# Kernel tuning notes

Hardware: AMD Instinct MI355X
Metric: run time of the kernel (lower is better)

Reference implementation:

```python
import jax, jax.numpy as jnp
from jax import lax
import numpy as np

D_MODEL = 1024
BATCH = 4
SEQ = 4096
DEPTH = 4
DEC_BATCH = 128
DEC_SEQ = 8
PAST_LEN = 8192

HEAD_DIM = 64
N_HEADS = 8
N_KV_HEADS = 2
GQA_GROUP = N_HEADS // N_KV_HEADS
D_ATTN = N_HEADS * HEAD_DIM
D_KV = N_KV_HEADS * HEAD_DIM
WINDOW = 128
BLOCK = 128
D_CONV = D_MODEL // 2
CONV_WIDTH = 31
POOL_WINDOWS = (2, 4, 8, 16)
N_POOL_GROUPS = len(POOL_WINDOWS)
POOL_GROUP_DIM = D_MODEL // N_POOL_GROUPS
POOL_BUF = max(POOL_WINDOWS) - 1
D_FF = -(-(8 * D_MODEL) // (3 * 256)) * 256
N_EVEN = (DEPTH + 1) // 2
N_ODD = DEPTH // 2
D_IN_EVEN = 2 * D_CONV + D_ATTN + 2 * D_KV
RMS_EPS = 1e-6
LN_EPS = 1e-5
NEG_INF = -1e30


def _rmsnorm(x, g):
    xf = x.astype(jnp.float32)
    y = xf * lax.rsqrt(jnp.mean(xf * xf, axis=-1, keepdims=True) + RMS_EPS)
    return (y * g.astype(jnp.float32)).astype(x.dtype)


def _layernorm(x, g, b):
    xf = x.astype(jnp.float32)
    mu = jnp.mean(xf, axis=-1, keepdims=True)
    var = jnp.mean(jnp.square(xf - mu), axis=-1, keepdims=True)
    y = (xf - mu) * lax.rsqrt(var + LN_EPS)
    return (y * g.astype(jnp.float32) + b.astype(jnp.float32)).astype(x.dtype)


def _alibi_slopes():
    return jnp.asarray(np.array([2.0 ** (-8.0 * (h + 1) / N_HEADS) for h in range(N_HEADS)], dtype=np.float32))


def _sink_attend(q, k, v, dist, valid, sinks):
    s = jnp.einsum('...qkgd,...skd->...kgqs', q, k).astype(jnp.float32) * (HEAD_DIM ** -0.5)
    slopes = _alibi_slopes().reshape(N_KV_HEADS, GQA_GROUP, 1, 1)
    s = s - slopes * dist.astype(jnp.float32)[..., None, None, :, :]
    s = jnp.where(valid[..., None, None, :, :], s, NEG_INF)
    sink = sinks.astype(jnp.float32).reshape(N_KV_HEADS, GQA_GROUP, 1, 1)
    m = jnp.maximum(jnp.max(s, axis=-1, keepdims=True), sink)
    p = jnp.exp(s - m)
    denom = jnp.sum(p, axis=-1, keepdims=True) + jnp.exp(sink - m)
    probs = (p / denom).astype(v.dtype)
    return jnp.einsum('...kgqs,...skd->...qkgd', probs, v)


def _swa_prompt(q, k, v, sinks):
    n, t = q.shape[0], q.shape[1]
    nb = t // BLOCK
    qb = q.reshape(n, nb, BLOCK, N_KV_HEADS, GQA_GROUP, HEAD_DIM)
    kb = k.reshape(n, nb, BLOCK, N_KV_HEADS, HEAD_DIM)
    vb = v.reshape(n, nb, BLOCK, N_KV_HEADS, HEAD_DIM)
    pad = ((0, 0), (1, 0), (0, 0), (0, 0), (0, 0))
    kk = jnp.concatenate([jnp.pad(kb, pad)[:, :-1], kb], axis=2)
    vv = jnp.concatenate([jnp.pad(vb, pad)[:, :-1], vb], axis=2)
    i = jnp.arange(BLOCK)[:, None]
    j = jnp.arange(2 * BLOCK)[None, :]
    dist = BLOCK + i - j
    blk = jnp.arange(nb)[:, None, None]
    valid = (dist >= 0) & (dist < WINDOW) & ((blk > 0) | (j >= BLOCK))
    out = _sink_attend(qb, kk, vv, dist, valid, sinks)
    keep = min(WINDOW, t)
    return out.reshape(n, t, D_ATTN), k[:, -keep:], v[:, -keep:]


def _swa_sample(q, k, v, k_buf, v_buf, sinks):
    n, t = q.shape[0], q.shape[1]
    buf_len = k_buf.shape[1]
    kk = jnp.concatenate([k_buf.astype(k.dtype), k], axis=1)
    vv = jnp.concatenate([v_buf.astype(v.dtype), v], axis=1)
    dist = buf_len + jnp.arange(t)[:, None] - jnp.arange(buf_len + t)[None, :]
    valid = (dist >= 0) & (dist < WINDOW)
    out = _sink_attend(q, kk, vv, dist, valid, sinks)
    return out.reshape(n, t, D_ATTN), kk[:, -buf_len:], vv[:, -buf_len:]


def _conformer_conv(u, buf, w_dw, b_dw, g, b):
    a, gate = jnp.split(u, 2, axis=-1)
    glu = a * jax.nn.sigmoid(gate)
    ext = jnp.concatenate([buf.astype(glu.dtype), glu], axis=1)
    y = lax.conv_general_dilated(ext, w_dw.astype(ext.dtype)[:, None, :], window_strides=(1,), padding='VALID',
                                 dimension_numbers=('NWC', 'WIO', 'NWC'), feature_group_count=D_CONV)
    y = y + b_dw.astype(y.dtype)
    y = jax.nn.silu(_layernorm(y, g, b))
    return y, ext[:, -(CONV_WIDTH - 1):]


def _even_layer(x, conv_buf, k_buf, v_buf, norm_g, w_in, q_norm, k_norm, sinks, w_dw, b_dw, cn_g, cn_b, w_out):
    n, t, _ = x.shape
    xn = _rmsnorm(x, norm_g)
    u = xn @ w_in
    o_q = 2 * D_CONV
    o_k = o_q + D_ATTN
    o_v = o_k + D_KV
    q = _rmsnorm(u[..., o_q:o_k].reshape(n, t, N_KV_HEADS, GQA_GROUP, HEAD_DIM), q_norm)
    k = _rmsnorm(u[..., o_k:o_v].reshape(n, t, N_KV_HEADS, HEAD_DIM), k_norm)
    v = u[..., o_v:].reshape(n, t, N_KV_HEADS, HEAD_DIM)
    conv_out, new_conv = _conformer_conv(u[..., :o_q], conv_buf, w_dw, b_dw, cn_g, cn_b)
    if k_buf is None:
        attn, new_k, new_v = _swa_prompt(q, k, v, sinks)
    else:
        attn, new_k, new_v = _swa_sample(q, k, v, k_buf, v_buf, sinks)
    y = jnp.concatenate([conv_out, attn.astype(conv_out.dtype)], axis=-1) @ w_out
    return x + y, new_conv, new_k, new_v


def _pool_mixer(xn, buf, pos0, w_pool, pool_scale):
    n, t, _ = xn.shape
    ext = jnp.concatenate([buf.astype(xn.dtype), xn], axis=1)
    cs = jnp.pad(jnp.cumsum(ext.astype(jnp.float32), axis=1), ((0, 0), (1, 0), (0, 0)))
    pos = pos0 + jnp.arange(t)
    xf = xn.astype(jnp.float32)
    groups = []
    for g, w in enumerate(POOL_WINDOWS):
        c0, c1 = g * POOL_GROUP_DIM, (g + 1) * POOL_GROUP_DIM
        hi = cs[:, POOL_BUF + 1:POOL_BUF + 1 + t, c0:c1]
        lo = cs[:, POOL_BUF + 1 - w:POOL_BUF + 1 - w + t, c0:c1]
        cnt = jnp.minimum(w, pos + 1).astype(jnp.float32)[:, None]
        groups.append((hi - lo) / cnt - xf[..., c0:c1])
    d = jnp.stack(groups, axis=2).astype(xn.dtype)
    y = jnp.einsum('btgc,gcd->btgd', d, w_pool).reshape(n, t, D_MODEL)
    return y * pool_scale.astype(y.dtype), ext[:, -POOL_BUF:]


def _odd_layer(x, pool_buf, pos0, norm_g, w_pool, pool_scale):
    y, new_buf = _pool_mixer(_rmsnorm(x, norm_g), pool_buf, pos0, w_pool, pool_scale)
    return x + y, new_buf


def _swiglu_ffn(x, g, w_gate, w_up, w_down):
    h = _rmsnorm(x, g)
    return x + (jax.nn.silu(h @ w_gate) * (h @ w_up)) @ w_down


def _trunk(x, conv_bufs, k_bufs, v_bufs, pool_bufs, pos0, norm_mix, norm_ffn, w_in, q_norm, k_norm, sinks,
           w_dw, b_dw, conv_norm_g, conv_norm_b, w_out, w_pool, pool_scale, w_gate, w_up, w_down):
    new_conv, new_k, new_v, new_pool = [], [], [], []
    for layer in range(DEPTH):
        i = layer // 2
        if layer % 2 == 0:
            kb = None if k_bufs is None else k_bufs[i]
            vb = None if v_bufs is None else v_bufs[i]
            x, c, kk, vv = _even_layer(x, conv_bufs[i], kb, vb, norm_mix[layer], w_in[i], q_norm[i], k_norm[i],
                                       sinks[i], w_dw[i], b_dw[i], conv_norm_g[i], conv_norm_b[i], w_out[i])
            new_conv.append(c)
            new_k.append(kk)
            new_v.append(vv)
        else:
            x, pb = _odd_layer(x, pool_bufs[i], pos0, norm_mix[layer], w_pool[i], pool_scale[i])
            new_pool.append(pb)
        x = _swiglu_ffn(x, norm_ffn[layer], w_gate[layer], w_up[layer], w_down[layer])
    return x, jnp.stack(new_conv), jnp.stack(new_k), jnp.stack(new_v), jnp.stack(new_pool)


def setup_inputs(seed: int = 0) -> dict:
    key = jax.random.key(seed)
    ks = jax.random.split(key, 24)
    f32 = jnp.float32

    def nrm(k, shape, scale):
        return jax.random.normal(k, shape, f32) * scale

    win_buf = min(WINDOW, PAST_LEN)
    return {
        'x_prompt': nrm(ks[0], (BATCH, SEQ, D_MODEL), 1.0),
        'x_sample': nrm(ks[1], (DEC_BATCH, DEC_SEQ, D_MODEL), 1.0),
        'cache_conv': nrm(ks[2], (N_EVEN, DEC_BATCH, CONV_WIDTH - 1, D_CONV), 0.5),
        'cache_k': nrm(ks[3], (N_EVEN, DEC_BATCH, win_buf, N_KV_HEADS, HEAD_DIM), 1.0),
        'cache_v': nrm(ks[4], (N_EVEN, DEC_BATCH, win_buf, N_KV_HEADS, HEAD_DIM), 1.0),
        'state_pool': nrm(ks[5], (N_ODD, DEC_BATCH, POOL_BUF, D_MODEL), 1.0),
        'norm_mix': 1.0 + nrm(ks[6], (DEPTH, D_MODEL), 0.02),
        'norm_ffn': 1.0 + nrm(ks[7], (DEPTH, D_MODEL), 0.02),
        'w_in': nrm(ks[8], (N_EVEN, D_MODEL, D_IN_EVEN), D_MODEL ** -0.5),
        'q_norm': 1.0 + nrm(ks[9], (N_EVEN, HEAD_DIM), 0.02),
        'k_norm': 1.0 + nrm(ks[10], (N_EVEN, HEAD_DIM), 0.02),
        'sinks': nrm(ks[11], (N_EVEN, N_HEADS), 0.5),
        'w_dw': nrm(ks[12], (N_EVEN, CONV_WIDTH, D_CONV), CONV_WIDTH ** -0.5),
        'b_dw': nrm(ks[13], (N_EVEN, D_CONV), 0.02),
        'conv_norm_g': 1.0 + nrm(ks[14], (N_EVEN, D_CONV), 0.02),
        'conv_norm_b': nrm(ks[15], (N_EVEN, D_CONV), 0.02),
        'w_out': nrm(ks[16], (N_EVEN, D_CONV + D_ATTN, D_MODEL), (D_CONV + D_ATTN) ** -0.5),
        'w_pool': nrm(ks[17], (N_ODD, N_POOL_GROUPS, POOL_GROUP_DIM, POOL_GROUP_DIM), POOL_GROUP_DIM ** -0.5),
        'pool_scale': 1.0 + nrm(ks[18], (N_ODD, D_MODEL), 0.02),
        'w_gate': nrm(ks[19], (DEPTH, D_MODEL, D_FF), D_MODEL ** -0.5),
        'w_up': nrm(ks[20], (DEPTH, D_MODEL, D_FF), D_MODEL ** -0.5),
        'w_down': nrm(ks[21], (DEPTH, D_FF, D_MODEL), D_FF ** -0.5),
    }


def reference(x_prompt, x_sample, cache_conv, cache_k, cache_v, state_pool, norm_mix, norm_ffn, w_in, q_norm,
              k_norm, sinks, w_dw, b_dw, conv_norm_g, conv_norm_b, w_out, w_pool, pool_scale, w_gate, w_up, w_down):
    n_p = x_prompt.shape[0]
    zero_conv = jnp.zeros((n_p, CONV_WIDTH - 1, D_CONV), x_prompt.dtype)
    zero_pool = jnp.zeros((n_p, POOL_BUF, D_MODEL), x_prompt.dtype)
    y_prompt, conv_p, k_p, v_p, pool_p = _trunk(
        x_prompt, [zero_conv] * N_EVEN, None, None, [zero_pool] * N_ODD, 0,
        norm_mix, norm_ffn, w_in, q_norm, k_norm, sinks, w_dw, b_dw, conv_norm_g, conv_norm_b, w_out,
        w_pool, pool_scale, w_gate, w_up, w_down)
    y_sample, conv_s, k_s, v_s, pool_s = _trunk(
        x_sample, cache_conv, cache_k, cache_v, state_pool, PAST_LEN,
        norm_mix, norm_ffn, w_in, q_norm, k_norm, sinks, w_dw, b_dw, conv_norm_g, conv_norm_b, w_out,
        w_pool, pool_scale, w_gate, w_up, w_down)
    return (y_prompt, y_sample, conv_p, k_p, v_p, pool_p, conv_s, k_s, v_s, pool_s)
```

## Files before the change

### kernel.hip

```cpp
#include <hip/hip_runtime.h>
#include <hip/hip_cooperative_groups.h>
#include <cstdio>
namespace cg = cooperative_groups;

#define LAS __attribute__((address_space(3)))
#ifndef DUP_PREP
#define DUP_PREP 0
#define DUP_IN 0
#define DUP_MIX 0
#define DUP_POOL1 0
#define DUP_GU 0
#define DUP_SYNC 0
#define DUP_DN 0
#endif
#ifndef X_GIN
#define X_GIN 1
#define X_GOUT 1
#define X_GPOOL 1
#define X_GGU 1
#define X_GDN 1
#endif
typedef unsigned short bf16_t;
typedef short bf16x8 __attribute__((ext_vector_type(8)));
typedef float f32x4 __attribute__((ext_vector_type(4)));
// ... 428 lines not shown
    f32x4 S = (f32x4){0.f, 0.f, 0.f, 0.f};
#pragma unroll
    for (int j = 0; j < W - 1; ++j) S += xr[j];
#pragma unroll
    for (int tt = 0; tt < TT; ++tt) {
        S += xr[tt + W - 1]; if (tt > 0) S -= xr[tt - 1];
        const int t = t0 + tt, cnt = (t + 1 < W) ? (t + 1) : W;
        const f32x4 cur = xr[tt + W - 1], d = S * __builtin_amdgcn_rcpf((float)cnt) - cur;
        u32x2 wv; wv.x = cvt_pk_bf16(d[0], d[1]); wv.y = cvt_pk_bf16(d[2], d[3]);
        *(u32x2*)(dgp + (size_t)tt * 256) = wv;
        if (t >= 4081) *(f32x4*)(outp_seq + (size_t)(t - 4081) * DM) = cur;
    }
}
template <int W>
__device__ __forceinline__ void pool_sample_strip(const bf16_t* X, const ssq_t* ssq, int row0, int c, f32x4 gm, const float* state_seq, bf16_t* dgp, float* outs_seq) {
    constexpr int TT = 8, NR = TT + W - 1;
    f32x4 xr[NR];
    { const float* stp = state_seq + (size_t)(15 - (W - 1)) * DM; asm volatile("" : "+v"(stp));
#pragma unroll
      for (int j = 0; j < W - 1; ++j) xr[j] = *(const f32x4*)(stp + (size_t)j * DM); }
    { const bf16_t* xp = X + (size_t)row0 * DM + c; asm volatile("" : "+v"(xp));
      const ssq_t* sp = ssq + row0;
#pragma unroll
      for (int j = 0; j < TT; ++j) { const float rs = ssq_rs(sp[j]); xr[W - 1 + j] = ld_bf4(xp + (size_t)j * DM) * rs * gm; } }
    f32x4 S = (f32x4){0.f, 0.f, 0.f, 0.f};
#pragma unroll
    for (int j = 0; j < W - 1; ++j) S += xr[j];
#pragma unroll
    for (int tt = 0; tt < TT; ++tt) {
        S += xr[tt + W - 1]; if (tt > 0) S -= xr[tt - 1];
        const f32x4 cur = xr[tt + W - 1], d = S * (1.0f / (float)W) - cur;
        u32x2 wv; wv.x = cvt_pk_bf16(d[0], d[1]); wv.y = cvt_pk_bf16(d[2], d[3]);
        *(u32x2*)(dgp + (size_t)tt * 256) = wv;
        *(f32x4*)(outs_seq + (size_t)(7 + tt) * DM) = cur;
    }
}
__device__ __forceinline__ void pool1_phase(const Params& p, int l, const ssq_t* ssq) {
    int tid = threadIdx.x; asm volatile("" : "+v"(tid));
    const int G = gridDim.x, bid = blockIdx.x, i = l >> 1;
    const bf16_t* X = (const bf16_t*)(p.ws + WS_XB); bf16_t* DG = (bf16_t*)(p.ws + WS_DG);
    const int cq = tid & 255, c = cq * 4, half = tid >> 8, g = __builtin_amdgcn_readfirstlane(cq >> 6);
    const f32x4 gm = *(const f32x4*)(p.in[I_NMIX] + l * DM + c);
    const float* spool = p.in[I_SPOOL] + (size_t)i * 128 * 15 * DM;
    float* outp = p.out + O_POOLP + (size_t)i * 4 * 15 * DM; float* outs = p.out + O_POOLS + (size_t)i * 128 * 15 * DM;
    for (int u = bid; u < MT / 32; u += G) {
        if (u < MP / 32) {
            const int row0 = u * 32 + half * 16, t0 = row0 & 4095, b = row0 >> 12;
            bf16_t* dgp = DG + ((size_t)g * MT + row0) * 256 + (c - 256 * g); float* op = outp + (size_t)b * 15 * DM + c;
            if (g == 0) pool_prompt_strip<2>(X, ssq, row0, t0, c, gm, dgp, op);
            else if (g == 1) pool_prompt_strip<4>(X, ssq, row0, t0, c, gm, dgp, op);
            else if (g == 2) pool_prompt_strip<8>(X, ssq, row0, t0, c, gm, dgp, op);
            else pool_prompt_strip<16>(X, ssq, row0, t0, c, gm, dgp, op);
        } else {
            const int s0 = (u - MP / 32) * 4;
#pragma unroll 1
            for (int q = 0; q < 2; ++q) {
                const int s = s0 + half * 2 + q, row0 = MP + s * 8;
                bf16_t* dgp = DG + ((size_t)g * MT + row0) * 256 + (c - 256 * g); float* op = outs + (size_t)s * 15 * DM + c; const float* st = spool + (size_t)s * 15 * DM + c;
                if (g == 0) pool_sample_strip<2>(X, ssq, row0, c, gm, st, dgp, op);
                else if (g == 1) pool_sample_strip<4>(X, ssq, row0, c, gm, st, dgp, op);
                else if (g == 2) pool_sample_strip<8>(X, ssq, row0, c, gm, st, dgp, op);
                else pool_sample_strip<16>(X, ssq, row0, c, gm, st, dgp, op);
            }
            for (int idx = tid; idx < 4 * 7 * 256; idx += 512) { const int c4 = (idx & 255) * 4, rr = (idx >> 8) % 7, sl = idx / (7 * 256);
                *(f32x4*)(outs + ((size_t)(s0 + sl) * 15 + rr) * DM + c4) = *(const f32x4*)(spool + ((size_t)(s0 + sl) * 15 + 8 + rr) * DM + c4); }
        }
    }
}

constexpr int KS_STRIDE = 72, VT_STRIDE = 264;

__device__ __forceinline__ void attn_item(const LAS bf16_t* Ks, const LAS bf16_t* Vt, int tile0, int r0, bool first, bool qvalid,
                                          const bf16_t* qptr, const float* qn, float slope, float sink, bf16_t* optr, int fr, int fq) {
    u32x4 raw0 = (u32x4){0u, 0u, 0u, 0u}, raw1 = raw0;
    if (qvalid) { raw0 = *(const u32x4*)(qptr); raw1 = *(const u32x4*)(qptr + 32); }
    float qf[16];
#pragma unroll
    for (int j = 0; j < 4; ++j) { qf[2 * j] = bflo(raw0[j]); qf[2 * j + 1] = bfhi(raw0[j]); qf[8 + 2 * j] = bflo(raw1[j]); qf[8 + 2 * j + 1] = bfhi(raw1[j]); }
    float ss = 0.f;
#pragma unroll
    for (int j = 0; j < 16; ++j) ss += qf[j] * qf[j];
    ss += __shfl_xor(ss, 16); ss += __shfl_xor(ss, 32);
    const float rq = rsqrtf(ss * (1.0f / 64.0f) + RMS_EPS) * 0.125f;
    bf16x8 q0, q1;
    {
        const f32x4 n0 = *(const f32x4*)(qn + fq * 8), n1 = *(const f32x4*)(qn + fq * 8 + 4), n2 = *(const f32x4*)(qn + 32 + fq * 8), n3 = *(const f32x4*)(qn + 32 + fq * 8 + 4);
        u32x4 a, b;
        a.x = cvt_pk_bf16(qf[0] * rq * n0[0], qf[1] * rq * n0[1]); a.y = cvt_pk_bf16(qf[2] * rq * n0[2], qf[3] * rq * n0[3]);
        a.z = cvt_pk_bf16(qf[4] * rq * n1[0], qf[5] * rq * n1[1]); a.w = cvt_pk_bf16(qf[6] * rq * n1[2], qf[7] * rq * n1[3]);
        b.x = cvt_pk_bf16(qf[8] * rq * n2[0], qf[9] * rq * n2[1]); b.y = cvt_pk_bf16(qf[10] * rq * n2[2], qf[11] * rq * n2[3]);
        b.z = cvt_pk_bf16(qf[12] * rq * n3[0], qf[13] * rq * n3[1]); b.w = cvt_pk_bf16(qf[14] * rq * n3[2], qf[15] * rq * n3[3]);
        q0 = __builtin_bit_cast(bf16x8, a); q1 = __builtin_bit_cast(bf16x8, b);
    }
    f32x4 s[9];
#pragma unroll
    for (int T = 0; T < 9; ++T) {
        const LAS bf16_t* kp = Ks + ((tile0 + T) * 16 + fr) * KS_STRIDE + fq * 8;
        const bf16x8 a0 = *(const LAS bf16x8*)(kp), a1 = *(const LAS bf16x8*)(kp + 32);
        f32x4 z = (f32x4){0.f, 0.f, 0.f, 0.f};
        z = __builtin_amdgcn_mfma_f32_16x16x32_bf16(a0, q0, z, 0, 0, 0);
        s[T] = __builtin_amdgcn_mfma_f32_16x16x32_bf16(a1, q1, z, 0, 0, 0);
    }
    __builtin_amdgcn_sched_barrier(0);
    int qi = r0 + fr; asm volatile("" : "+v"(qi));
    const int lim = first ? qi + 1 : 128;
    float mx = sink;
#pragma unroll
    for (int T = 0; T < 9; ++T)
#pragma unroll
        for (int j = 0; j < 4; ++j) {
            const int jk = (tile0 + T) * 16 + 4 * fq + j, dist = 128 + qi - jk;
            const bool valid = (unsigned)dist < (unsigned)lim;
            const float v = valid ? (s[T][j] - slope * (float)dist) : -1e30f;
            s[T][j] = v; mx = fmaxf(mx, v);
        }
    mx = fmaxf(mx, __shfl_xor(mx, 16)); mx = fmaxf(mx, __shfl_xor(mx, 32));
    float sum = 0.f;
#pragma unroll
    for (int T = 0; T < 9; ++T)
#pragma unroll
        for (int j = 0; j < 4; ++j) { const float e = __expf(s[T][j] - mx); s[T][j] = e; sum += e; }
    sum += __shfl_xor(sum, 16); sum += __shfl_xor(sum, 32);
    sum += __expf(sink - mx);
    const float inv = 1.0f / sum;
    __builtin_amdgcn_sched_barrier(0);
    f32x4 o[4];
#pragma unroll
    for (int dt = 0; dt < 4; ++dt) o[dt] = (f32x4){0.f, 0.f, 0.f, 0.f};
#pragma unroll
    for (int pp = 0; pp < 5; ++pp) {
        const int T0 = 2 * pp, T1 = (pp < 4) ? 2 * pp + 1 : 8;
        u32x4 pw;
        pw.x = cvt_pk_bf16(s[T0][0] * inv, s[T0][1] * inv); pw.y = cvt_pk_bf16(s[T0][2] * inv, s[T0][3] * inv);
        if (pp < 4) { pw.z = cvt_pk_bf16(s[T1][0] * inv, s[T1][1] * inv); pw.w = cvt_pk_bf16(s[T1][2] * inv, s[T1][3] * inv); } else { pw.z = 0u; pw.w = 0u; }
        const bf16x8 pf = __builtin_bit_cast(bf16x8, pw);
#pragma unroll
        for (int dt = 0; dt < 4; ++dt) {
            const LAS bf16_t* vp = Vt + (dt * 16 + fr) * VT_STRIDE + 4 * fq;
            const u32x2 v0 = *(const LAS u32x2*)(vp + (tile0 + T0) * 16), v1 = *(const LAS u32x2*)(vp + (tile0 + T1) * 16);
            u32x4 vw; vw.x = v0.x; vw.y = v0.y; vw.z = v1.x; vw.w = v1.y;
            o[dt] = __builtin_amdgcn_mfma_f32_16x16x32_bf16(__builtin_bit_cast(bf16x8, vw), pf, o[dt], 0, 0, 0);
        }
    }
    if (qvalid) {
#pragma unroll
        for (int dt = 0; dt < 4; ++dt) { u32x2 w; w.x = cvt_pk_bf16(o[dt][0], o[dt][1]); w.y = cvt_pk_bf16(o[dt][2], o[dt][3]); *(u32x2*)(optr + dt * 16) = w; }
    }
}

__device__ __forceinline__ void mixer_phase(const Params& p, int l, LAS unsigned char* lds) {
    const int G = gridDim.x, bid = blockIdx.x, i = l >> 1;
    const bf16_t* QKV = (const bf16_t*)(p.ws + WS_QKV); const bf16_t* GLU = (const bf16_t*)(p.ws + WS_GLU); bf16_t* CAT = (bf16_t*)(p.ws + WS_CAT);
    const float* qn = p.in[I_QN] + i * 64; const float* kn = p.in[I_KN] + i * 64; const float* sinks = p.in[I_SINK] + i * 8;
    constexpr int N_PA = 256, N_CV = 544, N_SA = 128;
    for (int u = bid; u < N_PA + N_CV + N_SA; u += G) {
        int tid = threadIdx.x; asm volatile("" : "+v"(tid));
        const int wave = tid >> 6, lane = tid & 63, fr = lane & 15, fq = lane >> 4;
        if (u < N_PA) {
#ifndef X_NOPA
            const int kh = u & 1, blk = (u >> 1) & 31, b = u >> 6;
            const int rowQ0 = b * 4096 + blk * 128, rowK0 = rowQ0 - 128;
            LAS bf16_t* Ks = (LAS bf16_t*)lds; LAS bf16_t* Vt = (LAS bf16_t*)(lds + 256 * KS_STRIDE * 2);
            const int chunk = tid & 7;
            const f32x4 kn0 = *(const f32x4*)(kn + chunk * 8), kn1 = *(const f32x4*)(kn + chunk * 8 + 4);
#pragma unroll 1
            for (int ps = 0; ps < 4; ++ps) {
                const int key = (tid >> 3) + 64 * ps;
                u32x4 kr = (u32x4){0u, 0u, 0u, 0u}, vr = kr;
                const bool have = (blk > 0) || (key >= 128);
                if (have) { const bf16_t* rp = QKV + (size_t)(rowK0 + key) * 768 + 512 + kh * 64 + chunk * 8; kr = *(const u32x4*)rp; vr = *(const u32x4*)(rp + 128); }
                float kf[8], vf[8];
#pragma unroll
                for (int j = 0; j < 4; ++j) { kf[2 * j] = bflo(kr[j]); kf[2 * j + 1] = bfhi(kr[j]); vf[2 * j] = bflo(vr[j]); vf[2 * j + 1] = bfhi(vr[j]); }
                float ss = 0.f;
#pragma unroll
                for (int j = 0; j < 8; ++j) ss += kf[j] * kf[j];
                ss += __shfl_xor(ss, 1); ss += __shfl_xor(ss, 2); ss += __shfl_xor(ss, 4);
                const float rk = rsqrtf(ss * (1.0f / 64.0f) + RMS_EPS);
#pragma unroll
                for (int j = 0; j < 4; ++j) { kf[j] *= rk * kn0[j]; kf[4 + j] *= rk * kn1[j]; }
                u32x4 kw; kw.x = cvt_pk_bf16(kf[0], kf[1]); kw.y = cvt_pk_bf16(kf[2], kf[3]); kw.z = cvt_pk_bf16(kf[4], kf[5]); kw.w = cvt_pk_bf16(kf[6], kf[7]);
                *(LAS u32x4*)(Ks + key * KS_STRIDE + chunk * 8) = kw;
#pragma unroll
                for (int j = 0; j < 4; ++j) { Vt[(chunk * 8 + 2 * j) * VT_STRIDE + key] = (bf16_t)(vr[j] & 0xffffu); Vt[(chunk * 8 + 2 * j + 1) * VT_STRIDE + key] = (bf16_t)(vr[j] >> 16); }
                if (blk == 31 && key >= 128) {
                    float* ko = p.out + O_KP + ((((size_t)i * 4 + b) * 128 + (key - 128)) * 2 + kh) * 64 + chunk * 8;
                    float* vo = p.out + O_VP + ((((size_t)i * 4 + b) * 128 + (key - 128)) * 2 + kh) * 64 + chunk * 8;
                    *(f32x4*)ko = (f32x4){kf[0], kf[1], kf[2], kf[3]}; *(f32x4*)(ko + 4) = (f32x4){kf[4], kf[5], kf[6], kf[7]};
                    *(f32x4*)vo = (f32x4){vf[0], vf[1], vf[2], vf[3]}; *(f32x4*)(vo + 4) = (f32x4){vf[4], vf[5], vf[6], vf[7]};
                }
            }
            __syncthreads();
            const int r0 = wave * 16;
#pragma unroll 1
            for (int g = 0; g < 4; ++g) {
                const int h = kh * 4 + g;
                const float slope = exp2f(-(float)(h + 1)), sink = sinks[h];
                const size_t row = (size_t)(rowQ0 + r0 + fr);
                attn_item(Ks, Vt, wave, r0, blk == 0, true, QKV + row * 768 + h * 64 + fq * 8, qn, slope, sink, CAT + row * DM + 512 + h * 64 + 4 * fq, fr, fq);
            }
            __syncthreads();
#endif
        } else if (u < N_PA + N_CV) {
#ifndef X_NOCV
            const int cu = u - N_PA, c2 = tid & 255, half = tid >> 8, c = c2 * 2; const bool prm = cu < 512;
            LAS float* ybuf = (LAS float*)lds;
            f32x2 wdw[31];
            { const float* wp = p.in[I_WDW] + (size_t)i * 31 * 512 + c; asm volatile("" : "+v"(wp));
#pragma unroll
              for (int j = 0; j < 31; ++j) { wdw[j] = *(const f32x2*)wp; wp += 512; asm volatile("" : "+v"(wp)); } }
            const f32x2 bias = *(const f32x2*)(p.in[I_BDW] + i * 512 + c);
            if (prm) {
#pragma unroll 1
                for (int q = 0; q < 2; ++q) {
                    const int b = cu >> 7, tl = half * 16 + q * 8, tb = (cu & 127) * 32 + tl;
                    f32x2 win[38];
                    if (tb >= 30) {
                        const bf16_t* gp = GLU + ((size_t)b * 4096 + tb - 30) * 512 + c; asm volatile("" : "+v"(gp));
#pragma unroll
                        for (int j = 0; j < 38; ++j) { const unsigned w = *(const unsigned*)gp; gp += 512; asm volatile("" : "+v"(gp)); win[j] = (f32x2){bflo(w), bfhi(w)}; }
                    } else {
                        int vz; asm volatile("v_mov_b32 %0, 0" : "=v"(vz));
                        const bf16_t* gp = GLU + (size_t)b * 4096 * 512 + c; asm volatile("" : "+v"(gp));
#pragma unroll
                        for (int j = 0; j < 38; ++j) { const int tj = tb - 30 + j + vz; const unsigned w = *(const unsigned*)gp; if (tj >= 0) gp += 512; asm volatile("" : "+v"(gp));
                            win[j] = tj < 0 ? (f32x2){0.f, 0.f} : (f32x2){bflo(w), bfhi(w)}; }
                    }
                    if (tb >= 4064) {
                        float* oc = p.out + O_CONVP + (((size_t)i * 4 + b) * 30) * 512 + c; asm volatile("" : "+v"(oc));
#pragma unroll
                        for (int j = 0; j < 8; ++j) { const int t = tb + j; if (t >= 4066) *(f32x2*)(oc + (size_t)(t - 4066) * 512) = win[30 + j]; }
                    }
#pragma unroll
                    for (int t = 0; t < 8; ++t) {
                        f32x2 y = bias;
#pragma unroll
                        for (int j = 0; j < 31; ++j) y += wdw[j] * win[t + j];
                        *(LAS f32x2*)(ybuf + (tl + t) * 512 + c) = y;
                    }
                }
            } else {
#pragma unroll 1
                for (int q = 0; q < 2; ++q) {
                    const int sl = half * 2 + q, s = (cu - 512) * 4 + sl;
                    f32x2 win[38];
                    const float* cc = p.in[I_CCONV] + (((size_t)i * 128 + s) * 30) * 512 + c; asm volatile("" : "+v"(cc));
                    const bf16_t* gs = GLU + ((size_t)MP + s * 8) * 512 + c; asm volatile("" : "+v"(gs));
#pragma unroll
                    for (int j = 0; j < 30; ++j) { win[j] = *(const f32x2*)cc; cc += 512; asm volatile("" : "+v"(cc)); }
#pragma unroll
                    for (int j = 0; j < 8; ++j) { const unsigned w = *(const unsigned*)gs; gs += 512; asm volatile("" : "+v"(gs)); win[30 + j] = (f32x2){bflo(w), bfhi(w)}; }
                    float* oc = p.out + O_CONVS + (((size_t)i * 128 + s) * 30) * 512 + c; asm volatile("" : "+v"(oc));
#pragma unroll
                    for (int j = 0; j < 30; ++j) { *(f32x2*)oc = win[8 + j]; oc += 512; asm volatile("" : "+v"(oc)); }
#pragma unroll
                    for (int t = 0; t < 8; ++t) {
                        f32x2 y = bias;
#pragma unroll
                        for (int j = 0; j < 31; ++j) y += wdw[j] * win[t + j];
                        *(LAS f32x2*)(ybuf + (sl * 8 + t) * 512 + c) = y;
                    }
                }
            }
            __syncthreads();
            {
                const float* gp = p.in[I_CNG] + i * 512 + lane * 8; const float* bp = p.in[I_CNB] + i * 512 + lane * 8;
                const f32x4 g0 = *(const f32x4*)gp, g1 = *(const f32x4*)(gp + 4), b0 = *(const f32x4*)bp, b1 = *(const f32x4*)(bp + 4);
#pragma unroll 1
                for (int q = 0; q < 4; ++q) {
                    const int tk = wave * 4 + q; const size_t row = prm ? (size_t)cu * 32 + tk : (size_t)MP + (size_t)(cu - 512) * 32 + tk;
                    const f32x4 v0 = *(const LAS f32x4*)(ybuf + tk * 512 + lane * 8), v1 = *(const LAS f32x4*)(ybuf + tk * 512 + lane * 8 + 4);
                    const float mean = wave_sum((v0[0] + v0[1]) + (v0[2] + v0[3]) + (v1[0] + v1[1]) + (v1[2] + v1[3])) * (1.0f / 512.0f);
                    const f32x4 d0 = v0 - mean, d1 = v1 - mean;
                    const float var = wave_sum((d0[0] * d0[0] + d0[1] * d0[1]) + (d0[2] * d0[2] + d0[3] * d0[3]) + (d1[0] * d1[0] + d1[1] * d1[1]) + (d1[2] * d1[2] + d1[3] * d1[3])) * (1.0f / 512.0f);
                    const float rs = rsqrtf(var + LN_EPS);
                    f32x4 o0 = d0 * rs * g0 + b0, o1 = d1 * rs * g1 + b1;
#pragma unroll
                    for (int j = 0; j < 4; ++j) { o0[j] = o0[j] * fast_sigmoid(o0[j]); o1[j] = o1[j] * fast_sigmoid(o1[j]); }
                    u32x4 w; w.x = cvt_pk_bf16(o0[0], o0[1]); w.y = cvt_pk_bf16(o0[2], o0[3]); w.z = cvt_pk_bf16(o1[0], o1[1]); w.w = cvt_pk_bf16(o1[2], o1[3]);
                    *(u32x4*)(CAT + row * DM + lane * 8) = w;
                }
            }
            __syncthreads();
#endif
        } else {
#ifndef X_NOSA
            const int s = u - N_PA - N_CV;
            LAS bf16_t* Ks = (LAS bf16_t*)lds; LAS bf16_t* Vt = (LAS bf16_t*)(lds + 2 * 144 * KS_STRIDE * 2);
            const int chunk = tid & 7;
            const f32x4 kn0 = *(const f32x4*)(kn + chunk * 8), kn1 = *(const f32x4*)(kn + chunk * 8 + 4);
#pragma unroll 1
            for (int it = tid; it < 2 * 144 * 8; it += 512) {
                const int kk = it >> 3, kh = kk / 144, key = kk % 144;
                float kf[8], vf[8];
#pragma unroll
                for (int j = 0; j < 8; ++j) { kf[j] = 0.f; vf[j] = 0.f; }
                const bool isnew = (key >= 128) && (key < 136);
                if (key < 128) {
                    const size_t off = ((((size_t)i * 128 + s) * 128 + key) * 2 + kh) * 64 + chunk * 8;
                    const f32x4 a0 = *(const f32x4*)(p.in[I_CK] + off), a1 = *(const f32x4*)(p.in[I_CK] + off + 4), c0 = *(const f32x4*)(p.in[I_CV] + off), c1 = *(const f32x4*)(p.in[I_CV] + off + 4);
#pragma unroll
                    for (int j = 0; j < 4; ++j) { kf[j] = a0[j]; kf[4 + j] = a1[j]; vf[j] = c0[j]; vf[4 + j] = c1[j]; }
                } else if (isnew) {
                    const bf16_t* rp = QKV + ((size_t)MP + s * 8 + (key - 128)) * 768 + 512 + kh * 64 + chunk * 8;
                    const u32x4 kr = *(const u32x4*)rp, vr = *(const u32x4*)(rp + 128);
#pragma unroll
                    for (int j = 0; j < 4; ++j) { kf[2 * j] = bflo(kr[j]); kf[2 * j + 1] = bfhi(kr[j]); vf[2 * j] = bflo(vr[j]); vf[2 * j + 1] = bfhi(vr[j]); }
                }
                float ss = 0.f;
#pragma unroll
                for (int j = 0; j < 8; ++j) ss += kf[j] * kf[j];
                ss += __shfl_xor(ss, 1); ss += __shfl_xor(ss, 2); ss += __shfl_xor(ss, 4);
                const float rk = rsqrtf(ss * (1.0f / 64.0f) + RMS_EPS);
                if (isnew) {
#pragma unroll
                    for (int j = 0; j < 4; ++j) { kf[j] *= rk * kn0[j]; kf[4 + j] *= rk * kn1[j]; }
                }
                u32x4 kw; kw.x = cvt_pk_bf16(kf[0], kf[1]); kw.y = cvt_pk_bf16(kf[2], kf[3]); kw.z = cvt_pk_bf16(kf[4], kf[5]); kw.w = cvt_pk_bf16(kf[6], kf[7]);
                *(LAS u32x4*)(Ks + (kh * 144 + key) * KS_STRIDE + chunk * 8) = kw;
                u32x4 vw; vw.x = cvt_pk_bf16(vf[0], vf[1]); vw.y = cvt_pk_bf16(vf[2], vf[3]); vw.z = cvt_pk_bf16(vf[4], vf[5]); vw.w = cvt_pk_bf16(vf[6], vf[7]);
#pragma unroll
                for (int j = 0; j < 4; ++j) { Vt[(kh * 64 + chunk * 8 + 2 * j) * VT_STRIDE + key] = (bf16_t)(vw[j] & 0xffffu); Vt[(kh * 64 + chunk * 8 + 2 * j + 1) * VT_STRIDE + key] = (bf16_t)(vw[j] >> 16); }
                if (key >= 8 && key < 136) {
                    const size_t oo = ((((size_t)i * 128 + s) * 128 + (key - 8)) * 2 + kh) * 64 + chunk * 8;
                    float* ko = p.out + O_KS + oo; float* vo = p.out + O_VS + oo;
                    *(f32x4*)ko = (f32x4){kf[0], kf[1], kf[2], kf[3]}; *(f32x4*)(ko + 4) = (f32x4){kf[4], kf[5], kf[6], kf[7]};
                    *(f32x4*)vo = (f32x4){vf[0], vf[1], vf[2], vf[3]}; *(f32x4*)(vo + 4) = (f32x4){vf[4], vf[5], vf[6], vf[7]};
                }
            }
            __syncthreads();
            {
                const int kh = wave >> 2, g = wave & 3, h = kh * 4 + g;
                const float slope = exp2f(-(float)(h + 1)), sink = sinks[h];
                const size_t row = (size_t)MP + s * 8 + (fr & 7);
                attn_item(Ks + kh * 144 * KS_STRIDE, Vt + kh * 64 * VT_STRIDE, 0, 0, false, fr < 8, QKV + row * 768 + h * 64 + fq * 8, qn, slope, sink, CAT + row * DM + 512 + h * 64 + 4 * fq, fr, fq);
            }
            __syncthreads();
#endif
        }
    }
}


__device__ __forceinline__ void splitk_reduce(float* Y, bf16_t* XB, ssq_t* ssq, const float* part, const pg8::StaticOrder& S, int KS) {
    int tid = threadIdx.x; asm volatile("" : "+v"(tid));
    const int wid = tid >> 6, lane = tid & 63, wr = wid >> 2, wc = wid & 3, fr = lane & 15, fq = lane >> 4;
    for (int task = blockIdx.x; task < 256; task += gridDim.x) {
        const int e = task >> 4, ai = (task >> 3) & 1, m = (task >> 1) & 3, bj = task & 1;
        pg8::Unit u; S.tile(256 + e, u);
        const float* pp = part + (size_t)(e * KS) * 65536 + (size_t)((((ai * 4 + m) * 2 + bj) * 2) * 2048) + (size_t)tid * 4;
        f32x4 a0 = (f32x4){0.f, 0.f, 0.f, 0.f}, a1 = a0;
        for (int k = 0; k < KS; ++k) { a0 += *(const f32x4*)(pp + (size_t)k * 65536); a1 += *(const f32x4*)(pp + (size_t)k * 65536 + 2048); }
        const int r = u.pm * 256 + ai * 128 + wr * 64 + m * 16 + fr, col = u.pn * 256 + bj * 128 + wc * 32 + 8 * fq;
        bf16_t* bp = XB + (size_t)r * DM + col;
        f32x4 x0, x1; bf8_to_f32(*(const u32x4*)bp, x0, x1);
        const f32x4 v0 = x0 + a0, v1 = x1 + a1;
        if (Y) { float* yp = Y + (size_t)r * DM + col; *(f32x4*)yp = v0; *(f32x4*)(yp + 4) = v1; }
        u32x4 w; w.x = cvt_pk_bf16(v0[0], v0[1]); w.y = cvt_pk_bf16(v0[2], v0[3]); w.z = cvt_pk_bf16(v1[0], v1[1]); w.w = cvt_pk_bf16(v1[2], v1[3]);
        *(u32x4*)bp = w;
        float ss = (v0[0] * v0[0] + v0[1] * v0[1]) + (v0[2] * v0[2] + v0[3] * v0[3]) + (v1[0] * v1[0] + v1[1] * v1[1]) + (v1[2] * v1[2] + v1[3] * v1[3]);
        ss += __shfl_xor(ss, 16); ss += __shfl_xor(ss, 32);
        if (fq == 0) ssq_add(ssq + r, ss);
    }
}

#define XB_TMO      128
#define XB_XCNT(j)  (256  + 64 * (j))
#define XB_XSUB(j)  (1280 + 64 * (j))
#define XB_XGEN(j)  (2304 + 64 * (j))
#define XB_TOP      3328
#define XB_TOPGEN   3392
#define XCD_BAR_WORDS 3456
#define XB_SPIN_CAP (1u << 22)
__device__ __forceinline__ unsigned xb_ld(unsigned* p)              { return __hip_atomic_load(p, __ATOMIC_RELAXED, __HIP_MEMORY_SCOPE_AGENT); }
__device__ __forceinline__ unsigned xb_add(unsigned* p, unsigned v) { return __hip_atomic_fetch_add(p, v, __ATOMIC_RELAXED, __HIP_MEMORY_SCOPE_AGENT); }
__device__ __forceinline__ unsigned xb_xcc_id() { return (unsigned)__builtin_amdgcn_s_getreg((3 << 11) | 20) & 0xFu; }
#define XB_SPIN(cond, bar) do { unsigned _sp = 0; while (cond) { __builtin_amdgcn_s_sleep(1); \
    if ((++_sp & 255u) == 0u) { if (xb_ld(&(bar)[XB_TMO])) break; if (_sp > XB_SPIN_CAP) { atomicAdd(&(bar)[XB_TMO], 1u); break; } } } } while (0)
struct XcdBarrier { unsigned* bar; unsigned x; volatile LAS unsigned* st; };
__device__ __forceinline__ XcdBarrier xcd_barrier_post(unsigned* bar, volatile LAS unsigned* st) {
    XcdBarrier b; b.bar = bar; b.x = xb_xcc_id(); b.st = st;
    if (threadIdx.x == 0) (void)xb_add(&bar[XB_XCNT(b.x)], 1u);
    return b;
}
__device__ __forceinline__ void xcd_barrier_complete(unsigned* bar, unsigned x, unsigned& nloc, unsigned& nx) {
    const unsigned G = gridDim.x * gridDim.y * gridDim.z;
    unsigned sum, cnt, mine, sp = 0u;
    for (;;) {
        sum = 0u; cnt = 0u; mine = 0u;
#pragma unroll
        for (unsigned j = 0; j < 16; ++j) { const unsigned c = xb_ld(&bar[XB_XCNT(j)]); sum += c; cnt += (c > 0u) ? 1u : 0u; mine = (j == x) ? c : mine; }
        if (sum == G) break;
        __builtin_amdgcn_s_sleep(1);
        if ((++sp & 255u) == 0u) { if (xb_ld(&bar[XB_TMO])) break; if (sp > XB_SPIN_CAP) { atomicAdd(&bar[XB_TMO], 1u); break; } }
    }
    nloc = mine > 0u ? mine : 1u; nx = cnt > 0u ? cnt : 1u;
}
__device__ __forceinline__ void xcd_barrier(const XcdBarrier& b) {
    asm volatile("s_waitcnt vmcnt(0)" ::: "memory");
    __syncthreads();
    if (threadIdx.x == 0) {
        unsigned* bar = b.bar;
        __builtin_amdgcn_s_waitcnt(0);
        unsigned nloc = b.st[0], nx = b.st[1];
        if (nloc == 0u) { xcd_barrier_complete(bar, b.x, nloc, nx); b.st[0] = nloc; b.st[1] = nx; }
        const unsigned old = xb_add(&bar[XB_XSUB(b.x)], 1u);
        const unsigned gen = old / nloc;
        if (old + 1u == (gen + 1u) * nloc) {
            __builtin_amdgcn_fence(__ATOMIC_RELEASE, "agent");
            asm volatile("s_waitcnt vmcnt(0)" ::: "memory");
            const unsigned og = xb_add(&bar[XB_TOP], 1u);
            const unsigned tg = og / nx;
            if (og + 1u == (tg + 1u) * nx) xb_add(&bar[XB_TOPGEN], 1u);
            else XB_SPIN(xb_ld(&bar[XB_TOPGEN]) == tg, bar);
            __builtin_amdgcn_fence(__ATOMIC_ACQUIRE, "agent");
            xb_add(&bar[XB_XGEN(b.x)], 1u);
            asm volatile("s_waitcnt vmcnt(0)" ::: "memory");
        } else {
            XB_SPIN(xb_ld(&bar[XB_XGEN(b.x)]) == gen, bar);
            __builtin_amdgcn_fence(__ATOMIC_ACQUIRE, "agent");
            asm volatile("s_waitcnt vmcnt(0)" ::: "memory");
        }
    }
    __syncthreads();
}

__global__ void __launch_bounds__(512, 2) fwd_megakernel(Params p) {
    extern __shared__ __attribute__((aligned(16))) unsigned char lds_raw[];
    LAS unsigned char* lds = (LAS unsigned char*)lds_raw;
    cg::grid_group grid = cg::this_grid();
    const int G = gridDim.x, bid = blockIdx.x;
    bf16_t* XB = (bf16_t*)(p.ws + WS_XB); ssq_t* SSQ = (ssq_t*)(p.ws + WS_SSQ); float* PART = (float*)(p.ws + WS_PART);
#define IN(k) (p.ph_lo <= (k) && (k) < p.ph_hi)
#define SYNC(k) do { if (p.ph_hi > (k) + 1) xcd_barrier(bar); } while (0)
    unsigned* barw = (unsigned*)(p.ws + WS_BAR);
    volatile LAS unsigned* bst = (volatile LAS unsigned*)(lds + 131072);
    if (threadIdx.x < 4) bst[threadIdx.x] = 0u;
    __syncthreads();
    XcdBarrier bar = xcd_barrier_post(barw, bst);
#ifndef X_NOPREP
// ... 80 lines not shown
```

Measured before the change: 1.934 ms.

## Split mixer phase into per-type loops, hoist conv weights, rebalance sample conv

The single mixed work loop in the mixer phase becomes three separate loops: prompt attention, conv, and sample attention. The sample attention loop is offset by block index so those units land on different blocks. The depthwise-conv weights and bias are now loaded once per phase instead of once per conv unit. Interior prompt conv units load their whole 46-row GLU window in one batch. Each sample conv unit now handles one sequence, with the two thread halves splitting the timesteps and the cache copy, which raises the unit count from 544 to 640 for better load balance. The cost is higher register pressure from the batched raw loads and hoisted weights, plus some duplicated cache-tail loads across the two halves.

```diff
diff --git a/kernel.hip b/kernel.hip
--- a/kernel.hip
+++ b/kernel.hip
@@ -604,11 +604,11 @@
     const int G = gridDim.x, bid = blockIdx.x, i = l >> 1;
     const bf16_t* QKV = (const bf16_t*)(p.ws + WS_QKV); const bf16_t* GLU = (const bf16_t*)(p.ws + WS_GLU); bf16_t* CAT = (bf16_t*)(p.ws + WS_CAT);
     const float* qn = p.in[I_QN] + i * 64; const float* kn = p.in[I_KN] + i * 64; const float* sinks = p.in[I_SINK] + i * 8;
-    constexpr int N_PA = 256, N_CV = 544, N_SA = 128;
-    for (int u = bid; u < N_PA + N_CV + N_SA; u += G) {
-        int tid = threadIdx.x; asm volatile("" : "+v"(tid));
-        const int wave = tid >> 6, lane = tid & 63, fr = lane & 15, fq = lane >> 4;
-        if (u < N_PA) {
+    constexpr int N_PA = 256, N_CV = 640, N_SA = 128;
+#define MIX_PRE int tid = threadIdx.x; asm volatile("" : "+v"(tid)); const int wave = tid >> 6, lane = tid & 63, fr = lane & 15, fq = lane >> 4; (void)wave; (void)fr; (void)fq;
+    for (int u = bid; u < N_PA; u += G) {
+        MIX_PRE
+        {
 #ifndef X_NOPA
             const int kh = u & 1, blk = (u >> 1) & 31, b = u >> 6;
             const int rowQ0 = b * 4096 + blk * 128, rowK0 = rowQ0 - 128;
@@ -653,36 +653,57 @@
             }
             __syncthreads();
 #endif
-        } else if (u < N_PA + N_CV) {
+        }
+    }
 #ifndef X_NOCV
-            const int cu = u - N_PA, c2 = tid & 255, half = tid >> 8, c = c2 * 2; const bool prm = cu < 512;
+    f32x2 wdw[31]; f32x2 bias;
+    { int t0 = threadIdx.x; asm volatile("" : "+v"(t0)); const int c0 = (t0 & 255) * 2;
+      const float* wp = p.in[I_WDW] + (size_t)i * 31 * 512 + c0; asm volatile("" : "+v"(wp));
+#pragma unroll
+      for (int j = 0; j < 31; ++j) { wdw[j] = *(const f32x2*)wp; wp += 512; asm volatile("" : "+v"(wp)); }
+      bias = *(const f32x2*)(p.in[I_BDW] + i * 512 + c0); }
+    for (int cu = bid; cu < N_CV; cu += G) {
+        MIX_PRE
+        {
+            const int c2 = tid & 255, half = tid >> 8, c = c2 * 2; const bool prm = cu < 512;
             LAS float* ybuf = (LAS float*)lds;
-            f32x2 wdw[31];
-            { const float* wp = p.in[I_WDW] + (size_t)i * 31 * 512 + c; asm volatile("" : "+v"(wp));
-#pragma unroll
-              for (int j = 0; j < 31; ++j) { wdw[j] = *(const f32x2*)wp; wp += 512; asm volatile("" : "+v"(wp)); } }
-            const f32x2 bias = *(const f32x2*)(p.in[I_BDW] + i * 512 + c);
-            if (prm) {
+            if (prm && ((cu & 127) * 32 + half * 16) >= 30) {
+                const int b = cu >> 7, tb0 = (cu & 127) * 32 + half * 16;
+                unsigned raw[46];
+                { const bf16_t* gp = GLU + ((size_t)b * 4096 + tb0 - 30) * 512 + c; asm volatile("" : "+v"(gp));
+#pragma unroll
+                  for (int j = 0; j < 46; ++j) { raw[j] = *(const unsigned*)gp; gp += 512; asm volatile("" : "+v"(gp)); } }
+                if (tb0 >= 4064) {
+                    float* oc = p.out + O_CONVP + (((size_t)i * 4 + b) * 30) * 512 + c; asm volatile("" : "+v"(oc));
+#pragma unroll
+                    for (int j = 0; j < 16; ++j) { const int t = tb0 + j; if (t >= 4066) *(f32x2*)(oc + (size_t)(t - 4066) * 512) = (f32x2){bflo(raw[30 + j]), bfhi(raw[30 + j])}; }
+                }
+#pragma unroll
+                for (int q = 0; q < 2; ++q) {
+                    f32x2 win[38];
+#pragma unroll
+                    for (int j = 0; j < 38; ++j) win[j] = (f32x2){bflo(raw[q * 8 + j]), bfhi(raw[q * 8 + j])};
+#pragma unroll
+                    for (int t = 0; t < 8; ++t) {
+                        f32x2 y = bias;
+#pragma unroll
+                        for (int j = 0; j < 31; ++j) y += wdw[j] * win[t + j];
+                        *(LAS f32x2*)(ybuf + (half * 16 + q * 8 + t) * 512 + c) = y;
+                    }
+                    __builtin_amdgcn_sched_barrier(0);
+                }
+            } else if (prm) {
 #pragma unroll 1
                 for (int q = 0; q < 2; ++q) {
                     const int b = cu >> 7, tl = half * 16 + q * 8, tb = (cu & 127) * 32 + tl;
                     f32x2 win[38];
-                    if (tb >= 30) {
-                        const bf16_t* gp = GLU + ((size_t)b * 4096 + tb - 30) * 512 + c; asm volatile("" : "+v"(gp));
-#pragma unroll
-                        for (int j = 0; j < 38; ++j) { const unsigned w = *(const unsigned*)gp; gp += 512; asm volatile("" : "+v"(gp)); win[j] = (f32x2){bflo(w), bfhi(w)}; }
-                    } else {
+                    {
                         int vz; asm volatile("v_mov_b32 %0, 0" : "=v"(vz));
                         const bf16_t* gp = GLU + (size_t)b * 4096 * 512 + c; asm volatile("" : "+v"(gp));
 #pragma unroll
                         for (int j = 0; j < 38; ++j) { const int tj = tb - 30 + j + vz; const unsigned w = *(const unsigned*)gp; if (tj >= 0) gp += 512; asm volatile("" : "+v"(gp));
                             win[j] = tj < 0 ? (f32x2){0.f, 0.f} : (f32x2){bflo(w), bfhi(w)}; }
                     }
-                    if (tb >= 4064) {
-                        float* oc = p.out + O_CONVP + (((size_t)i * 4 + b) * 30) * 512 + c; asm volatile("" : "+v"(oc));
-#pragma unroll
-                        for (int j = 0; j < 8; ++j) { const int t = tb + j; if (t >= 4066) *(f32x2*)(oc + (size_t)(t - 4066) * 512) = win[30 + j]; }
-                    }
 #pragma unroll
                     for (int t = 0; t < 8; ++t) {
                         f32x2 y = bias;
@@ -692,26 +713,32 @@
                     }
                 }
             } else {
-#pragma unroll 1
-                for (int q = 0; q < 2; ++q) {
-                    const int sl = half * 2 + q, s = (cu - 512) * 4 + sl;
-                    f32x2 win[38];
-                    const float* cc = p.in[I_CCONV] + (((size_t)i * 128 + s) * 30) * 512 + c; asm volatile("" : "+v"(cc));
-                    const bf16_t* gs = GLU + ((size_t)MP + s * 8) * 512 + c; asm volatile("" : "+v"(gs));
+                const int sq = cu - 512;
+                f32x2 win[34];
+                const float* cc = p.in[I_CCONV] + (((size_t)i * 128 + sq) * 30 + half * 4) * 512 + c; asm volatile("" : "+v"(cc));
+                const bf16_t* gs = GLU + ((size_t)MP + sq * 8) * 512 + c; asm volatile("" : "+v"(gs));
+                float* oc = p.out + O_CONVS + (((size_t)i * 128 + sq) * 30 + half * 15) * 512 + c; asm volatile("" : "+v"(oc));
+                if (half == 0) {
 #pragma unroll
                     for (int j = 0; j < 30; ++j) { win[j] = *(const f32x2*)cc; cc += 512; asm volatile("" : "+v"(cc)); }
 #pragma unroll
-                    for (int j = 0; j < 8; ++j) { const unsigned w = *(const unsigned*)gs; gs += 512; asm volatile("" : "+v"(gs)); win[30 + j] = (f32x2){bflo(w), bfhi(w)}; }
-                    float* oc = p.out + O_CONVS + (((size_t)i * 128 + s) * 30) * 512 + c; asm volatile("" : "+v"(oc));
-#pragma unroll
-                    for (int j = 0; j < 30; ++j) { *(f32x2*)oc = win[8 + j]; oc += 512; asm volatile("" : "+v"(oc)); }
-#pragma unroll
-                    for (int t = 0; t < 8; ++t) {
-                        f32x2 y = bias;
-#pragma unroll
-                        for (int j = 0; j < 31; ++j) y += wdw[j] * win[t + j];
-                        *(LAS f32x2*)(ybuf + (sl * 8 + t) * 512 + c) = y;
-                    }
+                    for (int j = 0; j < 4; ++j) { const unsigned w = *(const unsigned*)gs; gs += 512; asm volatile("" : "+v"(gs)); win[30 + j] = (f32x2){bflo(w), bfhi(w)}; }
+#pragma unroll
+                    for (int j = 0; j < 15; ++j) { *(f32x2*)oc = win[8 + j]; oc += 512; asm volatile("" : "+v"(oc)); }
+                } else {
+#pragma unroll
+                    for (int j = 0; j < 26; ++j) { win[j] = *(const f32x2*)cc; cc += 512; asm volatile("" : "+v"(cc)); }
+#pragma unroll
+                    for (int j = 0; j < 8; ++j) { const unsigned w = *(const unsigned*)gs; gs += 512; asm volatile("" : "+v"(gs)); win[26 + j] = (f32x2){bflo(w), bfhi(w)}; }
+#pragma unroll
+                    for (int j = 0; j < 15; ++j) { *(f32x2*)oc = win[19 + j]; oc += 512; asm volatile("" : "+v"(oc)); }
+                }
+#pragma unroll
+                for (int t = 0; t < 4; ++t) {
+                    f32x2 y = bias;
+#pragma unroll
+                    for (int j = 0; j < 31; ++j) y += wdw[j] * win[t + j];
+                    *(LAS f32x2*)(ybuf + (half * 4 + t) * 512 + c) = y;
                 }
             }
             __syncthreads();
@@ -719,8 +746,8 @@
                 const float* gp = p.in[I_CNG] + i * 512 + lane * 8; const float* bp = p.in[I_CNB] + i * 512 + lane * 8;
                 const f32x4 g0 = *(const f32x4*)gp, g1 = *(const f32x4*)(gp + 4), b0 = *(const f32x4*)bp, b1 = *(const f32x4*)(bp + 4);
 #pragma unroll 1
-                for (int q = 0; q < 4; ++q) {
-                    const int tk = wave * 4 + q; const size_t row = prm ? (size_t)cu * 32 + tk : (size_t)MP + (size_t)(cu - 512) * 32 + tk;
+                for (int q = 0; q < (prm ? 4 : 1); ++q) {
+                    const int tk = prm ? wave * 4 + q : wave; const size_t row = prm ? (size_t)cu * 32 + tk : (size_t)MP + (size_t)(cu - 512) * 8 + tk;
                     const f32x4 v0 = *(const LAS f32x4*)(ybuf + tk * 512 + lane * 8), v1 = *(const LAS f32x4*)(ybuf + tk * 512 + lane * 8 + 4);
                     const float mean = wave_sum((v0[0] + v0[1]) + (v0[2] + v0[3]) + (v1[0] + v1[1]) + (v1[2] + v1[3])) * (1.0f / 512.0f);
                     const f32x4 d0 = v0 - mean, d1 = v1 - mean;
@@ -734,10 +761,14 @@
                 }
             }
             __syncthreads();
+        }
+    }
 #endif
-        } else {
+    for (int s = bid - 128; s < N_SA; s += G) {
+        if (s < 0) continue;
+        MIX_PRE
+        {
 #ifndef X_NOSA
-            const int s = u - N_PA - N_CV;
             LAS bf16_t* Ks = (LAS bf16_t*)lds; LAS bf16_t* Vt = (LAS bf16_t*)(lds + 2 * 144 * KS_STRIDE * 2);
             const int chunk = tid & 7;
             const f32x4 kn0 = *(const f32x4*)(kn + chunk * 8), kn1 = *(const f32x4*)(kn + chunk * 8 + 4);
```

Measured after the change: 1.924 ms. Within noise of the previous version (-0.5%).
